# Kernel optimization log

Measured on AMD Instinct MI355X. Metric: run time of the kernel, lower is better.

The kernel has to match this reference:

```python
import jax, jax.numpy as jnp
from jax import lax

D_MODEL = 1024
BATCH = 1
SEQ = 16384
DEPTH = 1
DEC_BATCH = 16
DEC_SEQ = 32
PAST_LEN = 1024

CHUNK = 64
Q_BLOCK = 128

A_HEADS = 8
A_HEAD_DIM = 64
D_A = A_HEADS * A_HEAD_DIM
DECAY_LORA = 64
AAA_LORA = 64
GATE_LORA = 128
A_COLS = 3 * D_A + DECAY_LORA + AAA_LORA + GATE_LORA
A_SPLITS = (D_A, 2 * D_A, 3 * D_A, 3 * D_A + DECAY_LORA, 3 * D_A + DECAY_LORA + AAA_LORA)
LNX_EPS = A_HEAD_DIM * 1e-5

B_HEADS = 8
Q_LORA = 256
KV_LORA = 128
NOPE_DIM = 64
ROPE_DIM = 32
V_DIM = 64
D_B = B_HEADS * V_DIM
B_COLS = Q_LORA + KV_LORA + ROPE_DIM
ROPE_BASE = 10000.0
ATTN_SCALE = (NOPE_DIM + ROPE_DIM) ** -0.5
RMS_EPS = 1e-6

GATE_COLS = 2 * D_MODEL
N_IN = A_COLS + B_COLS + GATE_COLS

D_FF = -(-8 * D_MODEL // (3 * 256)) * 256
LN_EPS = 1e-5
DN_ALPHA = (2 * DEPTH) ** 0.25
DN_BETA = (8 * DEPTH) ** -0.25


def layer_norm(x, g, b):
    xf = x.astype(jnp.float32)
    mu = jnp.mean(xf, -1, keepdims=True)
    var = jnp.mean(jnp.square(xf - mu), -1, keepdims=True)
    return ((xf - mu) * lax.rsqrt(var + LN_EPS)).astype(x.dtype) * g + b


def rms_norm(x, g):
    xf = x.astype(jnp.float32)
    return (xf * lax.rsqrt(jnp.mean(xf * xf, -1, keepdims=True) + RMS_EPS)).astype(x.dtype) * g


def apply_rope(x, pos):
    half = ROPE_DIM // 2
    inv = ROPE_BASE ** (-jnp.arange(half, dtype=jnp.float32) / half)
    ang = pos.astype(jnp.float32)[:, None] * inv
    shape = (ang.shape[0],) + (1,) * (x.ndim - 3) + (half,)
    cos, sin = jnp.cos(ang).reshape(shape), jnp.sin(ang).reshape(shape)
    x1 = x[..., :half].astype(jnp.float32)
    x2 = x[..., half:].astype(jnp.float32)
    return jnp.concatenate([x1 * cos - x2 * sin, x1 * sin + x2 * cos], -1).astype(x.dtype)


def in_projection(x, w_in):
    p = x @ w_in
    return p[..., :A_COLS], p[..., A_COLS:A_COLS + B_COLS], p[..., A_COLS + B_COLS:]


def wkv_scan(r, w, k, v, aa, bb, s0):
    def step(S, inp):
        r_t, w_t, k_t, v_t, a_t, b_t = inp
        sa = jnp.einsum('bhvk,bhk->bhv', S, a_t)
        S = S * w_t[:, :, None, :] + sa[..., None] * b_t[:, :, None, :] + v_t[..., None] * k_t[:, :, None, :]
        return S, jnp.einsum('bhvk,bhk->bhv', S, r_t)
    xs = tuple(jnp.moveaxis(t, 1, 0) for t in (r, w, k, v, aa, bb))
    s_last, y = lax.scan(step, s0, xs)
    return s_last, jnp.moveaxis(y, 0, 1)


def rwkv_branch(p_a, shift_prev, wkv_prev, mu_shift, w0, w_w2, a0, w_a2, w_g2, k_k, k_a, r_k, lnx_g, lnx_b):
    B, T, _ = p_a.shape
    f32 = jnp.float32
    prev = jnp.concatenate([shift_prev.astype(p_a.dtype), p_a[:, :-1]], axis=1)
    xs = p_a + (prev - p_a) * mu_shift
    r, k, v, wd, ad, gd = jnp.split(xs, A_SPLITS, axis=-1)
    logw = -jax.nn.softplus(-(w0 + jnp.tanh(wd) @ w_w2).astype(f32)) - 0.5
    decay = jnp.exp(-jnp.exp(logw))
    a = jax.nn.sigmoid((a0 + ad @ w_a2).astype(f32))
    g = jax.nn.sigmoid(gd) @ w_g2
    heads = lambda t: t.astype(f32).reshape(B, T, A_HEADS, A_HEAD_DIM)
    kk = heads(k * k_k)
    kk = kk / jnp.maximum(jnp.linalg.norm(kk, axis=-1, keepdims=True), 1e-12)
    a_h = heads(a)
    k_h = heads(k.astype(f32) * (1.0 + (a - 1.0) * k_a.astype(f32)))
    r_h, v_h = heads(r), heads(v)
    s_last, y = wkv_scan(r_h, heads(decay), k_h, v_h, -kk, kk * a_h, wkv_prev.astype(f32))
    mu = jnp.mean(y, -1, keepdims=True)
    var = jnp.mean(jnp.square(y - mu), -1, keepdims=True)
    yn = ((y - mu) * lax.rsqrt(var + LNX_EPS)).reshape(B, T, D_A).astype(p_a.dtype) * lnx_g + lnx_b
    bonus = (jnp.sum(r_h * k_h * r_k.astype(f32), -1, keepdims=True) * v_h).reshape(B, T, D_A)
    out = (yn + bonus.astype(p_a.dtype)) * g
    return out, p_a[:, -1:], s_last.astype(wkv_prev.dtype)


def mla_project(p_b, pos, q_norm_g, w_uq, kv_norm_g):
    B, T, _ = p_b.shape
    cq = rms_norm(p_b[..., :Q_LORA], q_norm_g)
    ckv = rms_norm(p_b[..., Q_LORA:Q_LORA + KV_LORA], kv_norm_g)
    kpe = apply_rope(p_b[..., Q_LORA + KV_LORA:], pos)
    q = (cq @ w_uq).reshape(B, T, B_HEADS, NOPE_DIM + ROPE_DIM)
    return q[..., :NOPE_DIM], apply_rope(q[..., NOPE_DIM:], pos), ckv, kpe


def mla_expand(ckv, w_ukv):
    B, S, _ = ckv.shape
    kv = (ckv @ w_ukv).reshape(B, S, B_HEADS, NOPE_DIM + V_DIM)
    return kv[..., :NOPE_DIM], kv[..., NOPE_DIM:]


def attend(q_nope, q_pe, k_nope, k_pe, v, allowed):
    s = jnp.einsum('bqhd,bkhd->bhqk', q_nope, k_nope) + jnp.einsum('bqhr,bkr->bhqk', q_pe, k_pe)
    s = s.astype(jnp.float32) * ATTN_SCALE
    if allowed is not None:
        s = jnp.where(allowed, s, -jnp.inf)
    p = jax.nn.softmax(s, axis=-1).astype(v.dtype)
    return jnp.einsum('bhqk,bkhd->bqhd', p, v)


def mla_prompt_attention(q_nope, q_pe, k_nope, k_pe, v):
    B, S = q_nope.shape[:2]
    nb = S // Q_BLOCK
    blocks = lambda t: jnp.moveaxis(t.reshape((B, nb, Q_BLOCK) + t.shape[2:]), 1, 0)
    key_chunk = jnp.arange(S) // CHUNK

    def one_block(args):
        i, qn, qp = args
        q_chunk = (i * Q_BLOCK + jnp.arange(Q_BLOCK)) // CHUNK
        allowed = key_chunk[None, :] <= q_chunk[:, None]
        return attend(qn, qp, k_nope, k_pe, v, allowed)

    out = lax.map(one_block, (jnp.arange(nb), blocks(q_nope), blocks(q_pe)))
    return jnp.moveaxis(out, 0, 1).reshape(B, S, D_B)


def merge_and_channel_mix(x, y_a, y_b, g_cols, b_gate, w_o, ln1_g, ln1_b, w_gu, w_down, ln2_g, ln2_b):
    gates = jax.nn.sigmoid(g_cols + b_gate)
    m = gates[..., :D_MODEL] * y_a + gates[..., D_MODEL:] * y_b
    h = layer_norm(DN_ALPHA * x + m @ w_o, ln1_g, ln1_b)
    gu = h @ w_gu
    f = (jax.nn.silu(gu[..., :D_FF]) * gu[..., D_FF:]) @ w_down
    return layer_norm(DN_ALPHA * h + f, ln2_g, ln2_b)


def setup_inputs(seed: int = 0) -> dict:
    key = jax.random.key(seed)
    ks = iter(jax.random.split(key, 48))
    nrm = lambda shape, scale: jax.random.normal(next(ks), shape, jnp.float32) * scale
    return {
        "x_prompt": nrm((BATCH, SEQ, D_MODEL), 1.0),
        "x_sample": nrm((DEC_BATCH, DEC_SEQ, D_MODEL), 1.0),
        "cache_ckv": nrm((DEC_BATCH, PAST_LEN, KV_LORA), 1.0),
        "cache_kpe": nrm((DEC_BATCH, PAST_LEN, ROPE_DIM), 1.0),
        "state_wkv": nrm((DEC_BATCH, A_HEADS, A_HEAD_DIM, A_HEAD_DIM), 0.5),
        "state_shift": nrm((DEC_BATCH, 1, A_COLS), 1.0),
        "w_in": nrm((D_MODEL, N_IN), D_MODEL ** -0.5),
        "mu_shift": jax.random.uniform(next(ks), (A_COLS,), jnp.float32),
        "w0": nrm((D_A,), 0.5) - 0.5,
        "w_w2": nrm((DECAY_LORA, D_A), 0.1 * DECAY_LORA ** -0.5),
        "a0": nrm((D_A,), 0.5),
        "w_a2": nrm((AAA_LORA, D_A), 0.1 * AAA_LORA ** -0.5),
        "w_g2": nrm((GATE_LORA, D_A), GATE_LORA ** -0.5),
        "k_k": 0.85 + nrm((D_A,), 0.05),
        "k_a": 1.0 + nrm((D_A,), 0.05),
        "r_k": nrm((A_HEADS, A_HEAD_DIM), 0.1),
        "lnx_g": 1.0 + nrm((D_A,), 0.05),
        "lnx_b": nrm((D_A,), 0.02),
        "w_pa": nrm((D_A, D_MODEL), D_A ** -0.5),
        "q_norm_g": 1.0 + nrm((Q_LORA,), 0.05),
        "w_uq": nrm((Q_LORA, B_HEADS * (NOPE_DIM + ROPE_DIM)), Q_LORA ** -0.5),
        "kv_norm_g": 1.0 + nrm((KV_LORA,), 0.05),
        "w_ukv": nrm((KV_LORA, B_HEADS * (NOPE_DIM + V_DIM)), KV_LORA ** -0.5),
        "w_pb": nrm((D_B, D_MODEL), D_B ** -0.5),
        "b_gate": nrm((GATE_COLS,), 0.01),
        "w_o": nrm((D_MODEL, D_MODEL), DN_BETA * D_MODEL ** -0.5),
        "ln1_g": 1.0 + nrm((D_MODEL,), 0.05),
        "ln1_b": nrm((D_MODEL,), 0.02),
        "w_gu": nrm((D_MODEL, 2 * D_FF), D_MODEL ** -0.5),
        "w_down": nrm((D_FF, D_MODEL), DN_BETA * D_FF ** -0.5),
        "ln2_g": 1.0 + nrm((D_MODEL,), 0.05),
        "ln2_b": nrm((D_MODEL,), 0.02),
    }


def reference(x_prompt, x_sample, cache_ckv, cache_kpe, state_wkv, state_shift,
              w_in, mu_shift, w0, w_w2, a0, w_a2, w_g2, k_k, k_a, r_k, lnx_g, lnx_b, w_pa,
              q_norm_g, w_uq, kv_norm_g, w_ukv, w_pb,
              b_gate, w_o, ln1_g, ln1_b, w_gu, w_down, ln2_g, ln2_b):
    rwkv_w = (mu_shift, w0, w_w2, a0, w_a2, w_g2, k_k, k_a, r_k, lnx_g, lnx_b)
    tail_w = (b_gate, w_o, ln1_g, ln1_b, w_gu, w_down, ln2_g, ln2_b)

    y_prompt = x_prompt
    ckv_p = kpe_p = wkv_p = shift_p = None
    for _ in range(DEPTH):
        Bp, Tp, _ = y_prompt.shape
        pa, pb, pg = in_projection(y_prompt, w_in)
        shift0 = jnp.zeros((Bp, 1, A_COLS), y_prompt.dtype)
        wkv0 = jnp.zeros((Bp, A_HEADS, A_HEAD_DIM, A_HEAD_DIM), y_prompt.dtype)
        ya_p, shift_p, wkv_p = rwkv_branch(pa, shift0, wkv0, *rwkv_w)
        pos_p = jnp.arange(Tp)
        qn, qp, ckv_p, kpe_p = mla_project(pb, pos_p, q_norm_g, w_uq, kv_norm_g)
        kn, vv = mla_expand(ckv_p, w_ukv)
        yb_p = mla_prompt_attention(qn, qp, kn, kpe_p, vv)
        y_prompt = merge_and_channel_mix(y_prompt, ya_p @ w_pa, yb_p @ w_pb, pg, *tail_w)

    y_sample = x_sample
    ckv_s = kpe_s = wkv_s = shift_s = None
    for _ in range(DEPTH):
        Bs, Ts, _ = y_sample.shape
        pa, pb, pg = in_projection(y_sample, w_in)
        ya_s, shift_s, wkv_s = rwkv_branch(pa, state_shift, state_wkv, *rwkv_w)
        pos_s = PAST_LEN + jnp.arange(Ts)
        qn, qp, ckv_s, kpe_s = mla_project(pb, pos_s, q_norm_g, w_uq, kv_norm_g)
        ckv_all = jnp.concatenate([cache_ckv.astype(ckv_s.dtype), ckv_s], axis=1)
        kpe_all = jnp.concatenate([cache_kpe.astype(kpe_s.dtype), kpe_s], axis=1)
        kn, vv = mla_expand(ckv_all, w_ukv)
        yb_s = attend(qn, qp, kn, kpe_all, vv, None).reshape(Bs, Ts, D_B)
        y_sample = merge_and_channel_mix(y_sample, ya_s @ w_pa, yb_s @ w_pb, pg, *tail_w)

    return (y_prompt, y_sample, ckv_p, kpe_p, wkv_p, shift_p, ckv_s, kpe_s, wkv_s, shift_s)
```

## Files before the change

kernel.hip:

```cpp
#include <hip/hip_runtime.h>
#include <hip/hip_cooperative_groups.h>
#include <cstdio>
#include <cstdint>
namespace cg = cooperative_groups;


#ifndef PROBE_DUP
#define PROBE_DUP -1
#endif
#ifndef MULTI_LAUNCH
#define MULTI_LAUNCH 0
#endif

#define DI __device__ __forceinline__
typedef unsigned short bf16_t;
typedef short bf16x8 __attribute__((ext_vector_type(8)));
typedef short s16x4 __attribute__((ext_vector_type(4)));
typedef float f32x16 __attribute__((ext_vector_type(16)));
typedef float f32x4 __attribute__((ext_vector_type(4)));
typedef float f32x2 __attribute__((ext_vector_type(2)));
typedef unsigned u32x4 __attribute__((ext_vector_type(4)));
typedef unsigned u32x2 __attribute__((ext_vector_type(2)));
typedef __bf16 bf2_t __attribute__((ext_vector_type(2)));

constexpr int NP = 16384, NS = 512, NT = NP + NS;
constexpr int DM = 1024, ACOLS = 1792, BCOLS = 416, PABC = ACOLS + BCOLS  , NIN = 4256;
constexpr int DFF = 2816;
constexpr int PAST = 1024, DSEQ = 32, DB = 16, SKV = PAST + DSEQ  ;
constexpr int NKV = NP + DB * SKV  , NKVP = NKV + 64;
constexpr float DN_ALPHA = 1.189207115002721f;
constexpr float QSCALE = 0.10206207261596575f * 1.4426950408889634f;

constexpr size_t al256(size_t x) { return (x + 255) & ~(size_t)255; }
constexpr size_t O_WIN = 0;
constexpr size_t O_WUQ = O_WIN + al256((size_t)NIN * 1024 * 2);
constexpr size_t O_WUKV = O_WUQ + al256(768 * 256 * 2);
constexpr size_t O_WPA = O_WUKV + al256(1024 * 128 * 2);
constexpr size_t O_WPB = O_WPA + al256(1024 * 512 * 2);
constexpr size_t O_WO = O_WPB + al256(1024 * 512 * 2);
constexpr size_t O_WGU = O_WO + al256(1024 * 1024 * 2);
constexpr size_t O_WDN = O_WGU + al256((size_t)5632 * 1024 * 2);
constexpr size_t O_WW2 = O_WDN + al256((size_t)1024 * 2816 * 2);
constexpr size_t O_WA2 = O_WW2 + al256(512 * 64 * 2);
constexpr size_t O_WG2 = O_WA2 + al256(512 * 64 * 2);
constexpr size_t O_ROPE = O_WG2 + al256(512 * 128 * 2);
constexpr size_t O_CTR = O_ROPE + al256((size_t)NT * 32 * 4);
constexpr size_t O_PAB = O_CTR + 16384;
constexpr size_t SZ_T512 = (size_t)NT * 512 * 2;
constexpr size_t O_SIN = O_PAB + al256((size_t)NT * PABC * 2);
constexpr size_t O_G = O_SIN + 6 * SZ_T512;
constexpr size_t O_RK = O_G + SZ_T512;
constexpr size_t O_KNB = O_RK + al256((size_t)NT * 8 * 4);
constexpr size_t O_KPEB = O_KNB + al256((size_t)8 * NKVP * 64 * 2);
constexpr int SCC = 8, SCL = NP / SCC;
constexpr size_t WS_END = O_KPEB + al256((size_t)NKVP * 32 * 2);
constexpr size_t O_Y = O_PAB;
constexpr size_t O_E = O_Y + SZ_T512;
constexpr size_t O_YB = O_Y + (size_t)NT * 512 * 4;
constexpr size_t O_YA = O_YB + SZ_T512;
constexpr size_t O_H = O_PAB;
constexpr size_t O_M = O_SIN;
constexpr size_t O_Z = O_SIN + (size_t)NT * 1024 * 2;
constexpr size_t O_Z2 = O_PAB + (size_t)NT * 1024 * 2;
constexpr size_t O_ACT = O_SIN;
constexpr size_t OO_XB = 0;
constexpr size_t OO_Q = 0;
constexpr size_t OO_VT = (size_t)NT * 768 * 2;
constexpr size_t OO_GH = OO_VT + (size_t)8 * 64 * NKVP * 2;
constexpr size_t OO_SST = OO_GH + 2 * (size_t)8 * SCC * 4096 * 4;
static_assert(OO_SST + (size_t)SCC * 8 * 4096 * 2 <= (size_t)NT * 1024 * 4, "d_out scratch");
constexpr size_t F_Y = 0, F_CKVP = (size_t)NT * 1024, F_KPEP = F_CKVP + (size_t)NP * 128, F_WKVP = F_KPEP + (size_t)NP * 32,
                 F_SHP = F_WKVP + 32768, F_CKVS = F_SHP + 1792, F_KPES = F_CKVS + (size_t)NS * 128, F_WKVS = F_KPES + (size_t)NS * 32,
                 F_SHS = F_WKVS + (size_t)DB * 32768;

constexpr int LDS_CTRL = 3 * 49152;
constexpr int LDS_BYTES = LDS_CTRL + 256;
constexpr int NTHREADS = 512;

struct Params {
  const float* in[32];
  float* out;
  unsigned char* ws;
};

DI int tidx() { int t = threadIdx.x; asm volatile("" : "+v"(t)); return t; }
DI unsigned pk2(float a, float b) { f32x2 v = {a, b}; bf2_t r = __builtin_convertvector(v, bf2_t); return __builtin_bit_cast(unsigned, r); }
DI bf16_t f2bf(float a) { return (bf16_t)(pk2(a, 0.f) & 0xffffu); }
DI float bf2f(bf16_t x) { return __uint_as_float(((unsigned)x) << 16); }
DI void unpack8(u32x4 v, float* f) {
#pragma unroll
  for (int j = 0; j < 4; ++j) { f[2 * j] = __uint_as_float(v[j] << 16); f[2 * j + 1] = __uint_as_float(v[j] & 0xffff0000u); }
}
DI u32x4 pack8(const float* f) { u32x4 o; o[0] = pk2(f[0], f[1]); o[1] = pk2(f[2], f[3]); o[2] = pk2(f[4], f[5]); o[3] = pk2(f[6], f[7]); return o; }
DI float sigmoidf_(float x) { return 1.f / (1.f + __expf(-x)); }
DI float dpp_sum16(float x) {
  x += __builtin_bit_cast(float, __builtin_amdgcn_update_dpp(0, __builtin_bit_cast(int, x), 0xB1, 0xF, 0xF, true));
  x += __builtin_bit_cast(float, __builtin_amdgcn_update_dpp(0, __builtin_bit_cast(int, x), 0x4E, 0xF, 0xF, true));
  x += __builtin_bit_cast(float, __builtin_amdgcn_update_dpp(0, __builtin_bit_cast(int, x), 0x141, 0xF, 0xF, true));
  x += __builtin_bit_cast(float, __builtin_amdgcn_update_dpp(0, __builtin_bit_cast(int, x), 0x140, 0xF, 0xF, true));
  return x;
}
DI float sum32(float x) { x = dpp_sum16(x); x += __shfl_xor(x, 16); return x; }
DI float wave_sum(float v) {
#pragma unroll
  for (int o = 1; o < 64; o <<= 1) v += __shfl_xor(v, o);
  return v;
}
DI int crow(int i, int h) { return (i & 3) + 8 * (i >> 2) + 4 * h; }
#define MFMA32(a, b, c) __builtin_amdgcn_mfma_f32_32x32x16_bf16((a), (b), (c), 0, 0, 0)
DI int slot_of_token(int t) { return t < NP ? t : NP + ((t - NP) >> 5) * SKV + PAST + ((t - NP) & 31); }
DI const float* xrow(const Params& p, int t) { return t < NP ? p.in[0] + (size_t)t * DM : p.in[1] + (size_t)(t - NP) * DM; }

DI void conv_T(const float* W, int K, int N, bf16_t* WT, int mode, int gtid, int gsz) {
  const int ntask = (K / 8) * N;
  for (int id = gtid; id < ntask; id += gsz) {
    const int kc = id / N, n = id - kc * N, k0 = kc * 8;
    float f[8];
#pragma unroll
    for (int j = 0; j < 8; ++j) f[j] = W[(size_t)(k0 + j) * N + n];
    if (mode == 2) {
      *(u32x4*)(WT + ((size_t)((n >> 5) * (K >> 4) + (k0 >> 4)) * 64 + ((k0 >> 3) & 1) * 32 + (n & 31)) * 8) = pack8(f);
      continue;
    }
    int row = n;
    if (mode == 1) { const int nt = n >= DFF ? 1 : 0, j = n - nt * DFF; row = 128 * (j >> 6) + 64 * ((j & 63) >> 5) + 32 * nt + (j & 31); }
    *(u32x4*)(WT + (size_t)row * K + k0) = pack8(f);
  }
}
DI void conv_T_lds(const float* W, int K, int N, bf16_t* WT, int mode, unsigned char* lds, int gw, int ngw, int wave, int lane) {
  float* scr = (float*)(lds + wave * (64 * 33 * 4));
  const int nblk = N >> 5, nitem = (K >> 6) * nblk;
  for (int item = gw; item < nitem; item += ngw) {
    const int kb = item / nblk, nb = item - kb * nblk, k0 = kb * 64, n0 = nb * 32;
#pragma unroll 8
    for (int i = 0; i < 32; ++i) { const int kk = 2 * i + (lane >> 5); scr[kk * 33 + (lane & 31)] = W[(size_t)(k0 + kk) * N + n0 + (lane & 31)]; }
    asm volatile("s_waitcnt lgkmcnt(0)" ::: "memory");
    const int c = lane & 7;
// ... 561 lines not shown
      const unsigned char* kb = lds + (kt & 1) * AT_STAGE;
      const unsigned char* vb = kb + AT_KBYTES;
      f32x16 s0, s1;
      const float nm = -mrun;
#pragma unroll
      for (int i = 0; i < 16; ++i) { s0[i] = nm; s1[i] = nm; }
#pragma unroll
      for (int ks = 0; ks < 6; ++ks) {
        const bf16x8 a0 = *(const bf16x8*)(kb + r * AT_KSTRIDE + ks * 32 + h * 16);
        const bf16x8 a1 = *(const bf16x8*)(kb + (32 + r) * AT_KSTRIDE + ks * 32 + h * 16);
        s0 = MFMA32(a0, qf[ks], s0);
        s1 = MFMA32(a1, qf[ks], s1);
      }
      if (kt * 64 + 64 > nvalid) {
#pragma unroll
        for (int i = 0; i < 16; ++i) {
          const int key = kt * 64 + crow(i, h);
          if (key >= nvalid) s0[i] = -1e30f;
          if (key + 32 >= nvalid) s1[i] = -1e30f;
        }
      }
      float mx = s0[0];
#pragma unroll
      for (int i = 1; i < 16; ++i) mx = fmaxf(mx, s0[i]);
#pragma unroll
      for (int i = 0; i < 16; ++i) mx = fmaxf(mx, s1[i]);
      mx = fmaxf(mx, __shfl_xor(mx, 32));
      const bool far = fabsf(mx) > 20.f && mx > -1e29f;
      if (__builtin_amdgcn_ballot_w64(far) != 0ull) {
        const float delta = far ? mx : 0.f;
        const float alpha = __builtin_amdgcn_exp2f(-delta);
        mrun += delta; lsum *= alpha;
#pragma unroll
        for (int i = 0; i < 16; ++i) { o0[i] *= alpha; o1[i] *= alpha; s0[i] -= delta; s1[i] -= delta; }
      }
      float rs = 0.f;
#pragma unroll
      for (int i = 0; i < 16; ++i) { s0[i] = __builtin_amdgcn_exp2f(s0[i]); rs += s0[i]; }
#pragma unroll
      for (int i = 0; i < 16; ++i) { s1[i] = __builtin_amdgcn_exp2f(s1[i]); rs += s1[i]; }
      lsum += rs;
#pragma unroll
      for (int mt = 0; mt < 2; ++mt)
#pragma unroll
        for (int s = 0; s < 2; ++s) {
          const f32x16& sv = mt ? s1 : s0;
          u32x4 pw;
          pw[0] = pk2(sv[8 * s], sv[8 * s + 1]); pw[1] = pk2(sv[8 * s + 2], sv[8 * s + 3]);
          pw[2] = pk2(sv[8 * s + 4], sv[8 * s + 5]); pw[3] = pk2(sv[8 * s + 6], sv[8 * s + 7]);
          const bf16x8 pb = __builtin_bit_cast(bf16x8, pw);
          const int kbase = mt * 32 + 16 * s + 4 * h;
          {
            const s16x4 lo = *(const s16x4*)(vb + r * AT_VSTRIDE + kbase * 2);
            const s16x4 hi = *(const s16x4*)(vb + r * AT_VSTRIDE + (kbase + 8) * 2);
            const bf16x8 av = __builtin_shufflevector(lo, hi, 0, 1, 2, 3, 4, 5, 6, 7);
            o0 = MFMA32(av, pb, o0);
          }
          {
            const s16x4 lo = *(const s16x4*)(vb + (32 + r) * AT_VSTRIDE + kbase * 2);
            const s16x4 hi = *(const s16x4*)(vb + (32 + r) * AT_VSTRIDE + (kbase + 8) * 2);
            const bf16x8 av = __builtin_shufflevector(lo, hi, 0, 1, 2, 3, 4, 5, 6, 7);
            o1 = MFMA32(av, pb, o1);
          }
        }
    }
    if (more) lstore((kt + 1) & 1);
    __syncthreads();
  }
  if (active) {
    const float lt = lsum + __shfl_xor(lsum, 32);
    const float inv = 1.f / lt;
    bf16_t* dst = YB + (size_t)(qtok + r) * 512 + hd * 64;
#pragma unroll
    for (int g = 0; g < 4; ++g) {
      u32x2 a, b;
      a[0] = pk2(o0[4 * g] * inv, o0[4 * g + 1] * inv); a[1] = pk2(o0[4 * g + 2] * inv, o0[4 * g + 3] * inv);
      b[0] = pk2(o1[4 * g] * inv, o1[4 * g + 1] * inv); b[1] = pk2(o1[4 * g + 2] * inv, o1[4 * g + 3] * inv);
      *(u32x2*)(dst + 8 * g + 4 * h) = a;
      *(u32x2*)(dst + 32 + 8 * g + 4 * h) = b;
    }
  }
}

constexpr int SC_TOK = 32, SC_ARR = SC_TOK * 64 * 4, SC_STAGE = 5 * SC_ARR + SC_TOK * 32 * 4;
static_assert(2 * SC_STAGE <= LDS_BYTES, "lds scan");
template <bool DUAL>
DI void scan_job(const Params& p, unsigned char* lds, int head, int rowgrp, int tok0, int nsteps, int init_mode  ,
                 const float* init  , bool use_v, bf16_t* Y  , float* state_out  , bf16_t* Y2 = nullptr, float* state2 = nullptr) {
  const int tid = tidx(), wave = __builtin_amdgcn_readfirstlane(tid >> 6), lane = tid & 63;
  const bf16_t* SR = (const bf16_t*)(p.ws + O_SIN);
  const bf16_t* SK = SR + (size_t)NT * 512; const bf16_t* SV = SK + (size_t)NT * 512; const bf16_t* SA = SV + (size_t)NT * 512; const bf16_t* SB = SA + (size_t)NT * 512;
  const _Float16* SW = (const _Float16*)(SB + (size_t)NT * 512);
  u32x4 rg[3];
  auto gload = [&](int c) {
    const int tb = tok0 + c * SC_TOK;
#pragma unroll
    for (int i = 0; i < 3; ++i) {
      const int L = tid + NTHREADS * i;
      if (L < 1280) {
        const int arr = L >> 8, tok = (L & 255) >> 3, ch = L & 7;
        const bf16_t* base = arr == 0 ? SA : arr == 1 ? SB : arr == 2 ? (const bf16_t*)SW : arr == 3 ? SK : SR;
        rg[i] = *(const u32x4*)(base + (size_t)(tb + tok) * 512 + head * 64 + ch * 8);
      } else if (L < 1408) {
        const int vl = L - 1280, tok = vl >> 2, hf = vl & 3;
        rg[i] = *(const u32x4*)(SV + (size_t)(tb + tok) * 512 + head * 64 + rowgrp * 32 + hf * 8);
      }
    }
  };
  auto lstore = [&](int buf) {
    unsigned char* b = lds + buf * SC_STAGE;
#pragma unroll
    for (int i = 0; i < 3; ++i) {
      const int L = tid + NTHREADS * i;
      float f[8];
      if (L < 1280) {
        const int arr = L >> 8, tok = (L & 255) >> 3, ch = L & 7;
        if (arr == 2) {
#pragma unroll
          for (int j = 0; j < 4; ++j) {
            const unsigned u = rg[i][j];
            f[2 * j] = (float)__builtin_bit_cast(_Float16, (unsigned short)(u & 0xffffu));
            f[2 * j + 1] = (float)__builtin_bit_cast(_Float16, (unsigned short)(u >> 16));
          }
        } else unpack8(rg[i], f);
        float* d = (float*)(b + arr * SC_ARR + tok * 256 + ch * 32);
        *(f32x4*)d = (f32x4){f[0], f[1], f[2], f[3]};
        *(f32x4*)(d + 4) = (f32x4){f[4], f[5], f[6], f[7]};
      } else if (L < 1408) {
        const int vl = L - 1280, tok = vl >> 2, hf = vl & 3;
        unpack8(rg[i], f);
        if (!use_v) {
#pragma unroll
          for (int j = 0; j < 8; ++j) f[j] = 0.f;
        }
        float* d = (float*)(b + 5 * SC_ARR + tok * 128 + hf * 32);
        *(f32x4*)d = (f32x4){f[0], f[1], f[2], f[3]};
        *(f32x4*)(d + 4) = (f32x4){f[4], f[5], f[6], f[7]};
      }
    }
  };
  const int rl = lane >> 4, c = lane & 15;
  const int vrow = rowgrp * 32 + 4 * wave + rl;
  f32x4 s = {0.f, 0.f, 0.f, 0.f};
  if (init_mode == 1) s = *(const f32x4*)(init + vrow * 64 + 4 * c);
  if (init_mode == 2) { s[0] = (4 * c == vrow) ? 1.f : 0.f; s[1] = (4 * c + 1 == vrow) ? 1.f : 0.f; s[2] = (4 * c + 2 == vrow) ? 1.f : 0.f; s[3] = (4 * c + 3 == vrow) ? 1.f : 0.f; }
  f32x4 s2 = {(4 * c == vrow) ? 1.f : 0.f, (4 * c + 1 == vrow) ? 1.f : 0.f, (4 * c + 2 == vrow) ? 1.f : 0.f, (4 * c + 3 == vrow) ? 1.f : 0.f};
  gload(0); lstore(0);
  __syncthreads();
  const int nch = nsteps / SC_TOK;
  for (int ci = 0; ci < nch; ++ci) {
    const bool more = ci + 1 < nch;
    if (more) gload(ci + 1);
    {
      const unsigned char* b = lds + (ci & 1) * SC_STAGE + c * 16;
      const unsigned char* bv = lds + (ci & 1) * SC_STAGE + 5 * SC_ARR + (4 * wave + rl) * 4;
      bf16_t* yp = Y + (size_t)(tok0 + ci * SC_TOK + c) * 512 + head * 64 + vrow;
      bf16_t* yp2 = DUAL ? Y2 + (size_t)(tok0 + ci * SC_TOK + c) * 512 + head * 64 + vrow : nullptr;
      f32x4 A4[3], B4[3], W4[3], K4[3], R4[3]; float V1[3];
#define SC_LOAD(slot, t)                                                                                          \
      { A4[slot] = *(const f32x4*)(b + 0 * SC_ARR + (t) * 256); B4[slot] = *(const f32x4*)(b + 1 * SC_ARR + (t) * 256);    \
        W4[slot] = *(const f32x4*)(b + 2 * SC_ARR + (t) * 256); K4[slot] = *(const f32x4*)(b + 3 * SC_ARR + (t) * 256);    \
        R4[slot] = *(const f32x4*)(b + 4 * SC_ARR + (t) * 256); V1[slot] = *(const float*)(bv + (t) * 128); }
      SC_LOAD(0, 0) SC_LOAD(1, 1)
      float ysel = 0.f, ysel2 = 0.f;
#pragma unroll
      for (int t = 0; t < SC_TOK; ++t) {
        if (t + 2 < SC_TOK) SC_LOAD((t + 2) % 3, t + 2)
        const f32x4 a4 = A4[t % 3], b4 = B4[t % 3], w4 = W4[t % 3], k4 = K4[t % 3], r4 = R4[t % 3];
        const float vv = V1[t % 3];
        const f32x4 vk = vv * k4;
        float sa = (s[0] * a4[0] + s[2] * a4[2]) + (s[1] * a4[1] + s[3] * a4[3]);
        sa = dpp_sum16(sa);
        s = s * w4 + (sa * b4 + vk);
        float y = (s[0] * r4[0] + s[2] * r4[2]) + (s[1] * r4[1] + s[3] * r4[3]);
        y = dpp_sum16(y);
        ysel = (c == (t & 15)) ? y : ysel;
        if ((t & 15) == 15) yp[(size_t)(t - 15) * 512] = f2bf(ysel);
        if (DUAL) {
          float sb = (s2[0] * a4[0] + s2[2] * a4[2]) + (s2[1] * a4[1] + s2[3] * a4[3]);
          sb = dpp_sum16(sb);
          s2 = s2 * w4 + sb * b4;
          float y2 = (s2[0] * r4[0] + s2[2] * r4[2]) + (s2[1] * r4[1] + s2[3] * r4[3]);
          y2 = dpp_sum16(y2);
          ysel2 = (c == (t & 15)) ? y2 : ysel2;
          if ((t & 15) == 15) yp2[(size_t)(t - 15) * 512] = f2bf(ysel2);
        }
      }
#undef SC_LOAD
    }
    if (more) lstore((ci + 1) & 1);
    __syncthreads();
  }
  *(f32x4*)(state_out + vrow * 64 + 4 * c) = s;
  if (DUAL) *(f32x4*)(state2 + vrow * 64 + 4 * c) = s2;
}

constexpr int Q_PSCAN = 8 * (2 + 2 * (SCC - 1)), Q_PATT = 512, Q_SATT = 128, Q_SSCAN = 256, Q_TOTAL = Q_PSCAN + Q_PATT + Q_SATT + Q_SSCAN;
DI void phase3(const Params& p, unsigned char* lds) {
  volatile int* s_itemp = (volatile int*)(lds + LDS_CTRL);
  unsigned* ctr = (unsigned*)(p.ws + O_CTR);
  float* Gb = (float*)((unsigned char*)p.out + OO_GH);
  float* Hb = Gb + (size_t)8 * SCC * 4096;
  bf16_t* Y = (bf16_t*)(p.ws + O_Y);
  bf16_t* E = (bf16_t*)(p.ws + O_E);
  for (;;) {
    if (tidx() == 0) *s_itemp = (int)atomicAdd(ctr, 1u);
    __syncthreads();
    const int item = *s_itemp;
    __syncthreads();
    if (item >= Q_TOTAL) break;
    if (item < Q_PSCAN) {
      const int hd = item / (2 + 2 * (SCC - 1)), j = item % (2 + 2 * (SCC - 1));
      if (j < 2) scan_job<false>(p, lds, hd, j, 0, SCL, 0, nullptr, true, Y, Hb + ((size_t)hd * SCC) * 4096);
      else {
        const int jj = j - 2, c = 1 + (jj >> 1), k = jj & 1;
        scan_job<true>(p, lds, hd, k, c * SCL, SCL, 0, nullptr, true, Y, Hb + ((size_t)hd * SCC + c) * 4096, E, Gb + ((size_t)hd * SCC + c) * 4096);
      }
    } else if (item < Q_PSCAN + Q_PATT) {
      const int k = item - Q_PSCAN, qb = 63 - (k >> 3), hd = k & 7;
      attn_item(p, lds, hd, qb * 256, 8, 0, qb * 4 + 4, (qb * 4 + 4) * 64, true);
    } else if (item < Q_PSCAN + Q_PATT + Q_SATT) {
      const int k = item - Q_PSCAN - Q_PATT, b = k >> 3, hd = k & 7;
      attn_item(p, lds, hd, NP + b * 32, 1, NP + b * SKV, 17, SKV, false);
    } else {
      const int k = item - Q_PSCAN - Q_PATT - Q_SATT, b = k >> 4, hd = (k & 15) >> 1, rg = k & 1;
      scan_job<false>(p, lds, hd, rg, NP + b * 32, 32, 1, p.in[4] + ((size_t)b * 8 + hd) * 4096, true, Y, p.out + F_WKVS + ((size_t)b * 8 + hd) * 4096);
    }
  }
}

DI void phase3b(const Params& p, unsigned char* lds) {
  if (blockIdx.x >= 32) return;
  const int hd = blockIdx.x & 7, q = blockIdx.x >> 3, tid = tidx();
  const float* Gb = (const float*)((unsigned char*)p.out + OO_GH);
  const float* Hb = Gb + (size_t)8 * SCC * 4096;
  bf16_t* SST = (bf16_t*)((unsigned char*)p.out + OO_SST);
  float* S = (float*)lds;
  float* Gs = S + 16 * 65 + 3;
  Gs = (float*)lds + 1044;
  const int vl = tid >> 5, v = 16 * q + vl, k0 = (tid & 31) * 2;
  f32x2 cur = *(const f32x2*)(Hb + ((size_t)hd * SCC) * 4096 + v * 64 + k0);
  for (int c = 1; c < SCC; ++c) {
    const float* Gc = Gb + ((size_t)hd * SCC + c) * 4096;
    const f32x4 ga = *(const f32x4*)(Gc + tid * 8), gb2 = *(const f32x4*)(Gc + tid * 8 + 4);
    f32x2 o = *(const f32x2*)(Hb + ((size_t)hd * SCC + c) * 4096 + v * 64 + k0);
    __syncthreads();
    S[vl * 65 + k0] = cur[0]; S[vl * 65 + k0 + 1] = cur[1];
    *(f32x4*)(Gs + tid * 8) = ga; *(f32x4*)(Gs + tid * 8 + 4) = gb2;
    *(unsigned*)(SST + ((size_t)c * 8 + hd) * 4096 + v * 64 + k0) = pk2(cur[0], cur[1]);
    __syncthreads();
#pragma unroll 8
    for (int i = 0; i < 64; ++i) {
      const float sv = S[vl * 65 + i];
      const f32x2 g = *(const f32x2*)(Gs + i * 64 + k0);
      o[0] += sv * g[0]; o[1] += sv * g[1];
    }
    cur = o;
  }
  *(f32x2*)(p.out + F_WKVP + (size_t)hd * 4096 + v * 64 + k0) = cur;
}

DI void phase4a(const Params& p) {
  const int tid = tidx(), lane = tid & 63, r = lane & 31, hh = lane >> 5;
  const int gw = (blockIdx.x * NTHREADS + tid) >> 6, ngw = (gridDim.x * NTHREADS) >> 6;
  const bf16_t* Y = (const bf16_t*)(p.ws + O_Y);
  const bf16_t* E = (const bf16_t*)(p.ws + O_E);
  const bf16_t* SST = (const bf16_t*)((unsigned char*)p.out + OO_SST);
  const bf16_t* SV = (const bf16_t*)(p.ws + O_SIN) + 2 * (size_t)NT * 512;
  const bf16_t* G = (const bf16_t*)(p.ws + O_G);
  const float* RK = (const float*)(p.ws + O_RK);
  bf16_t* YA = (bf16_t*)(p.ws + O_YA);
  for (int task = gw; task < (NT / 32) * 8; task += ngw) {
    const int tile = task >> 3, hd = task & 7, t0 = tile * 32, t = t0 + r;
    f32x16 acc[2];
#pragma unroll
    for (int i = 0; i < 16; ++i) { acc[0][i] = 0.f; acc[1][i] = 0.f; }
    const int c = t0 < NP ? t0 / SCL : 0;
    if (c >= 1) {
      const bf16_t* sst = SST + ((size_t)c * 8 + hd) * 4096;
#pragma unroll
      for (int ks = 0; ks < 4; ++ks) {
        const bf16x8 bv = *(const bf16x8*)(E + (size_t)t * 512 + hd * 64 + ks * 16 + hh * 8);
#pragma unroll
        for (int mt = 0; mt < 2; ++mt) {
          const bf16x8 av = *(const bf16x8*)(sst + (mt * 32 + r) * 64 + ks * 16 + hh * 8);
          acc[mt] = MFMA32(av, bv, acc[mt]);
        }
      }
    }
    float sum = 0.f;
#pragma unroll
    for (int mt = 0; mt < 2; ++mt)
#pragma unroll
      for (int g = 0; g < 4; ++g) {
        const u32x2 yv = *(const u32x2*)(Y + (size_t)t * 512 + hd * 64 + mt * 32 + 8 * g + 4 * hh);
        acc[mt][4 * g] += __uint_as_float(yv[0] << 16); acc[mt][4 * g + 1] += __uint_as_float(yv[0] & 0xffff0000u);
        acc[mt][4 * g + 2] += __uint_as_float(yv[1] << 16); acc[mt][4 * g + 3] += __uint_as_float(yv[1] & 0xffff0000u);
        sum += (acc[mt][4 * g] + acc[mt][4 * g + 1]) + (acc[mt][4 * g + 2] + acc[mt][4 * g + 3]);
      }
    sum += __shfl_xor(sum, 32);
    const float mean = sum * (1.f / 64.f);
    float sq = 0.f;
#pragma unroll
    for (int mt = 0; mt < 2; ++mt)
#pragma unroll
      for (int i = 0; i < 16; ++i) { const float d = acc[mt][i] - mean; sq += d * d; }
    sq += __shfl_xor(sq, 32);
    const float rstd = rsqrtf(sq * (1.f / 64.f) + 64e-5f);
    const float bon = RK[(size_t)t * 8 + hd];
// ... 283 lines not shown
```

Measured before the change: 1.703 ms.

## Rework RWKV scan: full-head jobs with 8 lanes per row and 16 sequence chunks

Each scan job now covers all 64 value rows of a head instead of half. Each lane holds 8 state columns and reduces with an 8-lane DPP sum instead of a 16-lane one, so the V loads are shared and the reduction is shorter. The prompt sequence is cut into 16 chunks instead of 8, which keeps the job count for the parallel chunked scan the same. The cost is longer per-lane dependency chains, more registers, a shallower LDS prefetch and more work in the later chunk-combine phase.

```diff
diff --git a/kernel.hip b/kernel.hip
--- a/kernel.hip
+++ b/kernel.hip
@@ -52,7 +52,7 @@
 constexpr size_t O_RK = O_G + SZ_T512;
 constexpr size_t O_KNB = O_RK + al256((size_t)NT * 8 * 4);
 constexpr size_t O_KPEB = O_KNB + al256((size_t)8 * NKVP * 64 * 2);
-constexpr int SCC = 8, SCL = NP / SCC;
+constexpr int SCC = 16, SCL = NP / SCC;
 constexpr size_t WS_END = O_KPEB + al256((size_t)NKVP * 32 * 2);
 constexpr size_t O_Y = O_PAB;
 constexpr size_t O_E = O_Y + SZ_T512;
@@ -780,11 +780,18 @@
   }
 }
 
-constexpr int SC_TOK = 32, SC_ARR = SC_TOK * 64 * 4, SC_STAGE = 5 * SC_ARR + SC_TOK * 32 * 4;
-static_assert(2 * SC_STAGE <= LDS_BYTES, "lds scan");
+constexpr int SC_TOK = 32, SC_ARR = SC_TOK * 64 * 4, SC_STAGE = 6 * SC_ARR;
+static_assert(2 * SC_STAGE <= LDS_CTRL, "lds scan");
+DI float dpp_sum8(float x) {
+  x += __builtin_bit_cast(float, __builtin_amdgcn_update_dpp(0, __builtin_bit_cast(int, x), 0xB1, 0xF, 0xF, true));
+  x += __builtin_bit_cast(float, __builtin_amdgcn_update_dpp(0, __builtin_bit_cast(int, x), 0x4E, 0xF, 0xF, true));
+  x += __builtin_bit_cast(float, __builtin_amdgcn_update_dpp(0, __builtin_bit_cast(int, x), 0x141, 0xF, 0xF, true));
+  return x;
+}
+DI float hsum4(f32x4 x) { return (x[0] + x[2]) + (x[1] + x[3]); }
 template <bool DUAL>
-DI void scan_job(const Params& p, unsigned char* lds, int head, int rowgrp, int tok0, int nsteps, int init_mode  ,
-                 const float* init  , bool use_v, bf16_t* Y  , float* state_out  , bf16_t* Y2 = nullptr, float* state2 = nullptr) {
+DI void scan_job(const Params& p, unsigned char* lds, int head, int tok0, int nsteps, const float* init  ,
+                 bf16_t* Y  , float* state_out  , bf16_t* Y2 = nullptr, float* state2 = nullptr) {
   const int tid = tidx(), wave = __builtin_amdgcn_readfirstlane(tid >> 6), lane = tid & 63;
   const bf16_t* SR = (const bf16_t*)(p.ws + O_SIN);
   const bf16_t* SK = SR + (size_t)NT * 512; const bf16_t* SV = SK + (size_t)NT * 512; const bf16_t* SA = SV + (size_t)NT * 512; const bf16_t* SB = SA + (size_t)NT * 512;
@@ -794,55 +801,37 @@
     const int tb = tok0 + c * SC_TOK;
 #pragma unroll
     for (int i = 0; i < 3; ++i) {
-      const int L = tid + NTHREADS * i;
-      if (L < 1280) {
-        const int arr = L >> 8, tok = (L & 255) >> 3, ch = L & 7;
-        const bf16_t* base = arr == 0 ? SA : arr == 1 ? SB : arr == 2 ? (const bf16_t*)SW : arr == 3 ? SK : SR;
-        rg[i] = *(const u32x4*)(base + (size_t)(tb + tok) * 512 + head * 64 + ch * 8);
-      } else if (L < 1408) {
-        const int vl = L - 1280, tok = vl >> 2, hf = vl & 3;
-        rg[i] = *(const u32x4*)(SV + (size_t)(tb + tok) * 512 + head * 64 + rowgrp * 32 + hf * 8);
-      }
+      const int L = tid + NTHREADS * i, arr = L >> 8, tok = (L & 255) >> 3, ch = L & 7;
+      const bf16_t* base = arr == 0 ? SA : arr == 1 ? SB : arr == 2 ? (const bf16_t*)SW : arr == 3 ? SK : arr == 4 ? SR : SV;
+      rg[i] = *(const u32x4*)(base + (size_t)(tb + tok) * 512 + head * 64 + ch * 8);
     }
   };
   auto lstore = [&](int buf) {
     unsigned char* b = lds + buf * SC_STAGE;
 #pragma unroll
     for (int i = 0; i < 3; ++i) {
-      const int L = tid + NTHREADS * i;
+      const int L = tid + NTHREADS * i, arr = L >> 8, tok = (L & 255) >> 3, ch = L & 7;
       float f[8];
-      if (L < 1280) {
-        const int arr = L >> 8, tok = (L & 255) >> 3, ch = L & 7;
-        if (arr == 2) {
-#pragma unroll
-          for (int j = 0; j < 4; ++j) {
-            const unsigned u = rg[i][j];
-            f[2 * j] = (float)__builtin_bit_cast(_Float16, (unsigned short)(u & 0xffffu));
-            f[2 * j + 1] = (float)__builtin_bit_cast(_Float16, (unsigned short)(u >> 16));
-          }
-        } else unpack8(rg[i], f);
-        float* d = (float*)(b + arr * SC_ARR + tok * 256 + ch * 32);
-        *(f32x4*)d = (f32x4){f[0], f[1], f[2], f[3]};
-        *(f32x4*)(d + 4) = (f32x4){f[4], f[5], f[6], f[7]};
-      } else if (L < 1408) {
-        const int vl = L - 1280, tok = vl >> 2, hf = vl & 3;
-        unpack8(rg[i], f);
-        if (!use_v) {
-#pragma unroll
-          for (int j = 0; j < 8; ++j) f[j] = 0.f;
+      if (arr == 2) {
+#pragma unroll
+        for (int j = 0; j < 4; ++j) {
+          const unsigned u = rg[i][j];
+          f[2 * j] = (float)__builtin_bit_cast(_Float16, (unsigned short)(u & 0xffffu));
+          f[2 * j + 1] = (float)__builtin_bit_cast(_Float16, (unsigned short)(u >> 16));
         }
-        float* d = (float*)(b + 5 * SC_ARR + tok * 128 + hf * 32);
-        *(f32x4*)d = (f32x4){f[0], f[1], f[2], f[3]};
-        *(f32x4*)(d + 4) = (f32x4){f[4], f[5], f[6], f[7]};
-      }
+      } else unpack8(rg[i], f);
+      float* d = (float*)(b + arr * SC_ARR + tok * 256 + ch * 32);
+      *(f32x4*)d = (f32x4){f[0], f[1], f[2], f[3]};
+      *(f32x4*)(d + 4) = (f32x4){f[4], f[5], f[6], f[7]};
     }
   };
-  const int rl = lane >> 4, c = lane & 15;
-  const int vrow = rowgrp * 32 + 4 * wave + rl;
-  f32x4 s = {0.f, 0.f, 0.f, 0.f};
-  if (init_mode == 1) s = *(const f32x4*)(init + vrow * 64 + 4 * c);
-  if (init_mode == 2) { s[0] = (4 * c == vrow) ? 1.f : 0.f; s[1] = (4 * c + 1 == vrow) ? 1.f : 0.f; s[2] = (4 * c + 2 == vrow) ? 1.f : 0.f; s[3] = (4 * c + 3 == vrow) ? 1.f : 0.f; }
-  f32x4 s2 = {(4 * c == vrow) ? 1.f : 0.f, (4 * c + 1 == vrow) ? 1.f : 0.f, (4 * c + 2 == vrow) ? 1.f : 0.f, (4 * c + 3 == vrow) ? 1.f : 0.f};
+  const int rl = lane >> 3, c = lane & 7;
+  const int vrow = 8 * wave + rl;
+  f32x4 sl = {0.f, 0.f, 0.f, 0.f}, sh = {0.f, 0.f, 0.f, 0.f};
+  if (init) { sl = *(const f32x4*)(init + vrow * 64 + 8 * c); sh = *(const f32x4*)(init + vrow * 64 + 8 * c + 4); }
+  f32x4 tl, th;
+#pragma unroll
+  for (int j = 0; j < 4; ++j) { tl[j] = (8 * c + j == vrow) ? 1.f : 0.f; th[j] = (8 * c + 4 + j == vrow) ? 1.f : 0.f; }
   gload(0); lstore(0);
   __syncthreads();
   const int nch = nsteps / SC_TOK;
@@ -850,38 +839,40 @@
     const bool more = ci + 1 < nch;
     if (more) gload(ci + 1);
     {
-      const unsigned char* b = lds + (ci & 1) * SC_STAGE + c * 16;
-      const unsigned char* bv = lds + (ci & 1) * SC_STAGE + 5 * SC_ARR + (4 * wave + rl) * 4;
+      const unsigned char* b = lds + (ci & 1) * SC_STAGE + c * 32;
+      const unsigned char* bv = lds + (ci & 1) * SC_STAGE + 5 * SC_ARR + vrow * 4;
       bf16_t* yp = Y + (size_t)(tok0 + ci * SC_TOK + c) * 512 + head * 64 + vrow;
       bf16_t* yp2 = DUAL ? Y2 + (size_t)(tok0 + ci * SC_TOK + c) * 512 + head * 64 + vrow : nullptr;
-      f32x4 A4[3], B4[3], W4[3], K4[3], R4[3]; float V1[3];
-#define SC_LOAD(slot, t)                                                                                          \
-      { A4[slot] = *(const f32x4*)(b + 0 * SC_ARR + (t) * 256); B4[slot] = *(const f32x4*)(b + 1 * SC_ARR + (t) * 256);    \
-        W4[slot] = *(const f32x4*)(b + 2 * SC_ARR + (t) * 256); K4[slot] = *(const f32x4*)(b + 3 * SC_ARR + (t) * 256);    \
-        R4[slot] = *(const f32x4*)(b + 4 * SC_ARR + (t) * 256); V1[slot] = *(const float*)(bv + (t) * 128); }
-      SC_LOAD(0, 0) SC_LOAD(1, 1)
+      f32x4 AL[2], AH[2], BL[2], BH[2], WL[2], WH[2], KL[2], KH[2], RL[2], RH[2]; float V1[2];
+#define SC_LOAD(slot, t)                                                                                                        \
+      { AL[slot] = *(const f32x4*)(b + 0 * SC_ARR + (t) * 256); AH[slot] = *(const f32x4*)(b + 0 * SC_ARR + (t) * 256 + 16);    \
+        BL[slot] = *(const f32x4*)(b + 1 * SC_ARR + (t) * 256); BH[slot] = *(const f32x4*)(b + 1 * SC_ARR + (t) * 256 + 16);    \
+        WL[slot] = *(const f32x4*)(b + 2 * SC_ARR + (t) * 256); WH[slot] = *(const f32x4*)(b + 2 * SC_ARR + (t) * 256 + 16);    \
+        KL[slot] = *(const f32x4*)(b + 3 * SC_ARR + (t) * 256); KH[slot] = *(const f32x4*)(b + 3 * SC_ARR + (t) * 256 + 16);    \
+        RL[slot] = *(const f32x4*)(b + 4 * SC_ARR + (t) * 256); RH[slot] = *(const f32x4*)(b + 4 * SC_ARR + (t) * 256 + 16);    \
+        V1[slot] = *(const float*)(bv + (t) * 256); }
+      SC_LOAD(0, 0)
       float ysel = 0.f, ysel2 = 0.f;
 #pragma unroll
       for (int t = 0; t < SC_TOK; ++t) {
-        if (t + 2 < SC_TOK) SC_LOAD((t + 2) % 3, t + 2)
-        const f32x4 a4 = A4[t % 3], b4 = B4[t % 3], w4 = W4[t % 3], k4 = K4[t % 3], r4 = R4[t % 3];
-        const float vv = V1[t % 3];
-        const f32x4 vk = vv * k4;
-        float sa = (s[0] * a4[0] + s[2] * a4[2]) + (s[1] * a4[1] + s[3] * a4[3]);
-        sa = dpp_sum16(sa);
-        s = s * w4 + (sa * b4 + vk);
-        float y = (s[0] * r4[0] + s[2] * r4[2]) + (s[1] * r4[1] + s[3] * r4[3]);
-        y = dpp_sum16(y);
-        ysel = (c == (t & 15)) ? y : ysel;
-        if ((t & 15) == 15) yp[(size_t)(t - 15) * 512] = f2bf(ysel);
+        if (t + 1 < SC_TOK) SC_LOAD((t + 1) & 1, t + 1)
+        const f32x4 al = AL[t & 1], ah = AH[t & 1], bl = BL[t & 1], bh = BH[t & 1], wl = WL[t & 1], wh = WH[t & 1], kl = KL[t & 1], kh = KH[t & 1], rlo = RL[t & 1], rhi = RH[t & 1];
+        const float vv = V1[t & 1];
+        {
+          const float sa = dpp_sum8(hsum4(sl * al + sh * ah));
+          sl = sl * wl + (sa * bl + vv * kl);
+          sh = sh * wh + (sa * bh + vv * kh);
+          const float y = dpp_sum8(hsum4(sl * rlo + sh * rhi));
+          ysel = (c == (t & 7)) ? y : ysel;
+          if ((t & 7) == 7) yp[(size_t)(t - 7) * 512] = f2bf(ysel);
+        }
         if (DUAL) {
-          float sb = (s2[0] * a4[0] + s2[2] * a4[2]) + (s2[1] * a4[1] + s2[3] * a4[3]);
-          sb = dpp_sum16(sb);
-          s2 = s2 * w4 + sb * b4;
-          float y2 = (s2[0] * r4[0] + s2[2] * r4[2]) + (s2[1] * r4[1] + s2[3] * r4[3]);
-          y2 = dpp_sum16(y2);
-          ysel2 = (c == (t & 15)) ? y2 : ysel2;
-          if ((t & 15) == 15) yp2[(size_t)(t - 15) * 512] = f2bf(ysel2);
+          const float sa = dpp_sum8(hsum4(tl * al + th * ah));
+          tl = tl * wl + sa * bl;
+          th = th * wh + sa * bh;
+          const float y = dpp_sum8(hsum4(tl * rlo + th * rhi));
+          ysel2 = (c == (t & 7)) ? y : ysel2;
+          if ((t & 7) == 7) yp2[(size_t)(t - 7) * 512] = f2bf(ysel2);
         }
       }
 #undef SC_LOAD
@@ -889,11 +880,12 @@
     if (more) lstore((ci + 1) & 1);
     __syncthreads();
   }
-  *(f32x4*)(state_out + vrow * 64 + 4 * c) = s;
-  if (DUAL) *(f32x4*)(state2 + vrow * 64 + 4 * c) = s2;
-}
-
-constexpr int Q_PSCAN = 8 * (2 + 2 * (SCC - 1)), Q_PATT = 512, Q_SATT = 128, Q_SSCAN = 256, Q_TOTAL = Q_PSCAN + Q_PATT + Q_SATT + Q_SSCAN;
+  *(f32x4*)(state_out + vrow * 64 + 8 * c) = sl;
+  *(f32x4*)(state_out + vrow * 64 + 8 * c + 4) = sh;
+  if (DUAL) { *(f32x4*)(state2 + vrow * 64 + 8 * c) = tl; *(f32x4*)(state2 + vrow * 64 + 8 * c + 4) = th; }
+}
+
+constexpr int Q_PSCAN = 8 * SCC, Q_PATT = 512, Q_SATT = 128, Q_SSCAN = 128, Q_TOTAL = Q_PSCAN + Q_PATT + Q_SATT + Q_SSCAN;
 DI void phase3(const Params& p, unsigned char* lds) {
   volatile int* s_itemp = (volatile int*)(lds + LDS_CTRL);
   unsigned* ctr = (unsigned*)(p.ws + O_CTR);
@@ -908,12 +900,9 @@
     __syncthreads();
     if (item >= Q_TOTAL) break;
     if (item < Q_PSCAN) {
-      const int hd = item / (2 + 2 * (SCC - 1)), j = item % (2 + 2 * (SCC - 1));
-      if (j < 2) scan_job<false>(p, lds, hd, j, 0, SCL, 0, nullptr, true, Y, Hb + ((size_t)hd * SCC) * 4096);
-      else {
-        const int jj = j - 2, c = 1 + (jj >> 1), k = jj & 1;
-        scan_job<true>(p, lds, hd, k, c * SCL, SCL, 0, nullptr, true, Y, Hb + ((size_t)hd * SCC + c) * 4096, E, Gb + ((size_t)hd * SCC + c) * 4096);
-      }
+      const int hd = item / SCC, c = item % SCC;
+      if (c == 0) scan_job<false>(p, lds, hd, 0, SCL, nullptr, Y, Hb + ((size_t)hd * SCC) * 4096);
+      else scan_job<true>(p, lds, hd, c * SCL, SCL, nullptr, Y, Hb + ((size_t)hd * SCC + c) * 4096, E, Gb + ((size_t)hd * SCC + c) * 4096);
     } else if (item < Q_PSCAN + Q_PATT) {
       const int k = item - Q_PSCAN, qb = 63 - (k >> 3), hd = k & 7;
       attn_item(p, lds, hd, qb * 256, 8, 0, qb * 4 + 4, (qb * 4 + 4) * 64, true);
@@ -921,8 +910,8 @@
       const int k = item - Q_PSCAN - Q_PATT, b = k >> 3, hd = k & 7;
       attn_item(p, lds, hd, NP + b * 32, 1, NP + b * SKV, 17, SKV, false);
     } else {
-      const int k = item - Q_PSCAN - Q_PATT - Q_SATT, b = k >> 4, hd = (k & 15) >> 1, rg = k & 1;
-      scan_job<false>(p, lds, hd, rg, NP + b * 32, 32, 1, p.in[4] + ((size_t)b * 8 + hd) * 4096, true, Y, p.out + F_WKVS + ((size_t)b * 8 + hd) * 4096);
+      const int k = item - Q_PSCAN - Q_PATT - Q_SATT, b = k >> 3, hd = k & 7;
+      scan_job<false>(p, lds, hd, NP + b * 32, 32, p.in[4] + ((size_t)b * 8 + hd) * 4096, Y, p.out + F_WKVS + ((size_t)b * 8 + hd) * 4096);
     }
   }
 }
```

Result: faster. 1.636 ms (-3.9%).
